# Performance work log

Hardware: AMD Instinct MI355X
Metric: run time of the kernel (lower is better)

Reference implementation:

```python
import jax, jax.numpy as jnp
from jax import lax

D_MODEL = 2048
BATCH = 2
SEQ = 8192
DEPTH = 1
DEC_BATCH = 16
DEC_SEQ = 16
PAST_LEN = 4096

FOX_HEADS = 8
FOX_HEAD_DIM = 128
FOX_WIDTH = FOX_HEADS * FOX_HEAD_DIM
FOX_SCALE = FOX_HEAD_DIM ** -0.5
Q_BLOCK = 128
FORGET_BIAS_INIT = 3.0
SGU_GROUPS = 8
SGU_CHUNK = 128
SGU_WIDTH = 1024
SGU_GROUP_DIM = SGU_WIDTH // SGU_GROUPS
PEER_HEADS = 8
PEER_N_KEYS = 128
PEER_N_EXPERTS = PEER_N_KEYS * PEER_N_KEYS
PEER_TOPK = 16
PEER_KEY_DIM = 256
PEER_BLOCK = 128
IN_WIDTH = 3 * FOX_WIDTH + FOX_HEADS + 2 * SGU_WIDTH + 2 * D_MODEL
RMS_EPS = 1e-6
NEG_INF = -1e30


def rms_norm(x, g):
    xf = x.astype(jnp.float32)
    y = xf * lax.rsqrt(jnp.mean(xf * xf, axis=-1, keepdims=True) + RMS_EPS)
    return (y * g.astype(jnp.float32)).astype(x.dtype)


def mixer_inputs(h, w_in, b_forget, q_norm_g, k_norm_g, v_norm_g):
    b, s, _ = h.shape
    z = h @ w_in
    o1 = FOX_WIDTH
    o2 = 2 * FOX_WIDTH
    o3 = 3 * FOX_WIDTH
    o4 = o3 + FOX_HEADS
    o5 = o4 + SGU_WIDTH
    o6 = o5 + SGU_WIDTH
    o7 = o6 + D_MODEL
    q, k, v, f, u_s, v_s, gate_a, gate_b = jnp.split(z, [o1, o2, o3, o4, o5, o6, o7], axis=-1)
    q = rms_norm(q.reshape(b, s, FOX_HEADS, FOX_HEAD_DIM), q_norm_g)
    k = rms_norm(k.reshape(b, s, FOX_HEADS, FOX_HEAD_DIM), k_norm_g)
    v = v.reshape(b, s, FOX_HEADS, FOX_HEAD_DIM)
    logf = jax.nn.log_sigmoid((f + b_forget).astype(jnp.float32))
    u_s = jax.nn.gelu(u_s)
    v_s = rms_norm(jax.nn.gelu(v_s), v_norm_g)
    return q, k, v, logf, u_s, v_s, gate_a, gate_b


def fox_block(q, fq, qpos, k, v, fk, kpos):
    logits = jnp.einsum('bqhd,bkhd->bhqk', q, k).astype(jnp.float32) * FOX_SCALE
    decay = jnp.transpose(fq, (0, 2, 1))[..., :, None] - jnp.transpose(fk, (0, 2, 1))[..., None, :]
    mask = kpos[None, :] <= qpos[:, None]
    logits = jnp.where(mask, logits + decay, NEG_INF)
    p = jax.nn.softmax(logits, axis=-1).astype(v.dtype)
    return jnp.einsum('bhqk,bkhd->bqhd', p, v)


def fox_prompt(q, k, v, logf):
    b, s = q.shape[0], q.shape[1]
    nb = s // Q_BLOCK
    fcum = jnp.cumsum(logf, axis=1)
    pos = jnp.arange(s)
    qb = q.reshape(b, nb, Q_BLOCK, FOX_HEADS, FOX_HEAD_DIM).swapaxes(0, 1)
    fb = fcum.reshape(b, nb, Q_BLOCK, FOX_HEADS).swapaxes(0, 1)
    pb = pos.reshape(nb, Q_BLOCK)
    out = lax.map(lambda a: fox_block(a[0], a[1], a[2], k, v, fcum, pos), (qb, fb, pb))
    return out.swapaxes(0, 1).reshape(b, s, FOX_WIDTH)


def fox_sample(q, k, v, logf, cache_k, cache_v, cache_logf):
    b, t = q.shape[0], q.shape[1]
    p = cache_k.shape[1]
    k_all = jnp.concatenate([cache_k.astype(k.dtype), k], axis=1)
    v_all = jnp.concatenate([cache_v.astype(v.dtype), v], axis=1)
    fcum = jnp.cumsum(jnp.concatenate([cache_logf.astype(jnp.float32), logf], axis=1), axis=1)
    kpos = jnp.arange(p + t)
    qpos = p + jnp.arange(t)
    out = fox_block(q, fcum[:, p:], qpos, k_all, v_all, fcum, kpos)
    return out.reshape(b, t, FOX_WIDTH)


def sgu_prompt(u, v, w_s, b_s):
    b, s, _ = u.shape
    nc = s // SGU_CHUNK
    vb = v.reshape(b, nc, SGU_CHUNK, SGU_GROUPS, SGU_GROUP_DIM)
    w = jnp.tril(w_s)
    mixed = jnp.einsum('gij,bnjgc->bnigc', w, vb) + jnp.transpose(b_s)[:, :, None].astype(v.dtype)
    return u * mixed.reshape(b, s, SGU_WIDTH)


def sgu_sample(u, v, w_s, b_s):
    b, t, _ = u.shape
    vb = v.reshape(b, t, SGU_GROUPS, SGU_GROUP_DIM)
    w = jnp.tril(w_s)[:, :t, :t]
    mixed = jnp.einsum('gij,bjgc->bigc', w, vb) + jnp.transpose(b_s[:, :t])[:, :, None].astype(v.dtype)
    return u * mixed.reshape(b, t, SGU_WIDTH)


def merge_branches(o_a, o_b, gate_a, gate_b, w_out_a, w_out_b, w_out):
    y = jax.nn.sigmoid(gate_a) * (o_a @ w_out_a) + jax.nn.sigmoid(gate_b) * (o_b @ w_out_b)
    return y @ w_out


def peer_ffn(xn, w_q, q_norm_g, sub_keys, table_u, table_v):
    b, s, d = xn.shape
    n = b * s
    xf = xn.reshape(n, d)
    pad = (-n) % PEER_BLOCK
    xf = jnp.pad(xf, ((0, pad), (0, 0)))
    blocks = xf.reshape(-1, PEER_BLOCK, d)

    def one_block(xb):
        q = rms_norm((xb @ w_q).reshape(-1, PEER_HEADS, PEER_KEY_DIM), q_norm_g)
        half = PEER_KEY_DIM // 2
        s1 = jnp.einsum('nhd,hkd->nhk', q[..., :half], sub_keys[:, 0]).astype(jnp.float32)
        s2 = jnp.einsum('nhd,hkd->nhk', q[..., half:], sub_keys[:, 1]).astype(jnp.float32)
        t1, i1 = lax.top_k(s1, PEER_TOPK)
        t2, i2 = lax.top_k(s2, PEER_TOPK)
        cand = (t1[..., :, None] + t2[..., None, :]).reshape(-1, PEER_HEADS, PEER_TOPK * PEER_TOPK)
        cidx = (i1[..., :, None] * PEER_N_KEYS + i2[..., None, :]).reshape(-1, PEER_HEADS, PEER_TOPK * PEER_TOPK)
        st, sel = lax.top_k(cand, PEER_TOPK)
        eidx = jnp.take_along_axis(cidx, sel, axis=-1)
        g = jax.nn.softmax(st, axis=-1)
        u_sel = jnp.take(table_u, eidx, axis=0)
        a = jax.nn.gelu(jnp.einsum('nd,nhkd->nhk', xb, u_sel).astype(jnp.float32))
        v_sel = jnp.take(table_v, eidx, axis=0)
        return jnp.einsum('nhk,nhkd->nd', (g * a).astype(xb.dtype), v_sel)

    y = lax.map(one_block, blocks).reshape(-1, d)[:n]
    return y.reshape(b, s, d)


def setup_inputs(seed: int = 0) -> dict:
    key = jax.random.key(seed)
    ks = jax.random.split(key, 22)
    L = DEPTH

    def nrm(k, shape, scale):
        return jax.random.normal(k, shape, jnp.float32) * scale

    return {
        'x_prompt': nrm(ks[0], (BATCH, SEQ, D_MODEL), 1.0),
        'x_sample': nrm(ks[1], (DEC_BATCH, DEC_SEQ, D_MODEL), 1.0),
        'cache_k': nrm(ks[2], (L, DEC_BATCH, PAST_LEN, FOX_HEADS, FOX_HEAD_DIM), 1.0),
        'cache_v': nrm(ks[3], (L, DEC_BATCH, PAST_LEN, FOX_HEADS, FOX_HEAD_DIM), 1.0),
        'cache_logf': jax.nn.log_sigmoid(FORGET_BIAS_INIT + nrm(ks[4], (L, DEC_BATCH, PAST_LEN, FOX_HEADS), 1.0)),
        'norm_mix_g': 1.0 + nrm(ks[5], (L, D_MODEL), 0.02),
        'w_in': nrm(ks[6], (L, D_MODEL, IN_WIDTH), D_MODEL ** -0.5),
        'b_forget': FORGET_BIAS_INIT + nrm(ks[7], (L, FOX_HEADS), 0.5),
        'q_norm_g': 1.0 + nrm(ks[8], (L, FOX_HEAD_DIM), 0.02),
        'k_norm_g': 1.0 + nrm(ks[9], (L, FOX_HEAD_DIM), 0.02),
        'v_norm_g': 1.0 + nrm(ks[10], (L, SGU_WIDTH), 0.02),
        'w_spatial': nrm(ks[11], (L, SGU_GROUPS, SGU_CHUNK, SGU_CHUNK), SGU_CHUNK ** -0.5),
        'b_spatial': 1.0 + nrm(ks[12], (L, SGU_GROUPS, SGU_CHUNK), 0.1),
        'w_out_a': nrm(ks[13], (L, FOX_WIDTH, D_MODEL), FOX_WIDTH ** -0.5),
        'w_out_b': nrm(ks[14], (L, SGU_WIDTH, D_MODEL), SGU_WIDTH ** -0.5),
        'w_out': nrm(ks[15], (L, D_MODEL, D_MODEL), D_MODEL ** -0.5),
        'norm_ffn_g': 1.0 + nrm(ks[16], (L, D_MODEL), 0.02),
        'w_peer_q': nrm(ks[17], (L, D_MODEL, PEER_HEADS * PEER_KEY_DIM), D_MODEL ** -0.5),
        'peer_q_norm_g': 1.0 + nrm(ks[18], (L, PEER_KEY_DIM), 0.02),
        'peer_sub_keys': nrm(ks[19], (L, PEER_HEADS, 2, PEER_N_KEYS, PEER_KEY_DIM // 2), (PEER_KEY_DIM // 2) ** -0.5),
        'peer_u': nrm(ks[20], (L, PEER_N_EXPERTS, D_MODEL), D_MODEL ** -0.5),
        'peer_v': nrm(ks[21], (L, PEER_N_EXPERTS, D_MODEL), 0.1),
    }


def reference(x_prompt, x_sample, cache_k, cache_v, cache_logf, norm_mix_g, w_in, b_forget,
              q_norm_g, k_norm_g, v_norm_g, w_spatial, b_spatial, w_out_a, w_out_b, w_out,
              norm_ffn_g, w_peer_q, peer_q_norm_g, peer_sub_keys, peer_u, peer_v):
    xp = x_prompt
    xs = x_sample
    kp_l, vp_l, fp_l = [], [], []
    ks_l, vs_l, fs_l, us_l = [], [], [], []
    for l in range(DEPTH):
        h = rms_norm(xp, norm_mix_g[l])
        q, k, v, logf, u_s, v_s, ga, gb = mixer_inputs(h, w_in[l], b_forget[l], q_norm_g[l], k_norm_g[l], v_norm_g[l])
        o_a = fox_prompt(q, k, v, logf)
        o_b = sgu_prompt(u_s, v_s, w_spatial[l], b_spatial[l])
        xp = xp + merge_branches(o_a, o_b, ga, gb, w_out_a[l], w_out_b[l], w_out[l])
        xp = xp + peer_ffn(rms_norm(xp, norm_ffn_g[l]), w_peer_q[l], peer_q_norm_g[l], peer_sub_keys[l], peer_u[l], peer_v[l])
        kp_l.append(k)
        vp_l.append(v)
        fp_l.append(logf)

        h = rms_norm(xs, norm_mix_g[l])
        q, k, v, logf, u_s, v_s, ga, gb = mixer_inputs(h, w_in[l], b_forget[l], q_norm_g[l], k_norm_g[l], v_norm_g[l])
        o_a = fox_sample(q, k, v, logf, cache_k[l], cache_v[l], cache_logf[l])
        o_b = sgu_sample(u_s, v_s, w_spatial[l], b_spatial[l])
        xs = xs + merge_branches(o_a, o_b, ga, gb, w_out_a[l], w_out_b[l], w_out[l])
        xs = xs + peer_ffn(rms_norm(xs, norm_ffn_g[l]), w_peer_q[l], peer_q_norm_g[l], peer_sub_keys[l], peer_u[l], peer_v[l])
        ks_l.append(k)
        vs_l.append(v)
        fs_l.append(logf)
        us_l.append(v_s)
    return (xp, xs, jnp.stack(kp_l), jnp.stack(vp_l), jnp.stack(fp_l),
            jnp.stack(ks_l), jnp.stack(vs_l), jnp.stack(fs_l), jnp.stack(us_l))
```

## Files before the change

### kernel.hip

```cpp
#include <hip/hip_runtime.h>
#include <hip/hip_bf16.h>
#include <hip/hip_cooperative_groups.h>
#include <cstdio>
#include <cstdint>
#include <cmath>
#define MK_LAUNCHES 1
namespace pg8 {
#define PG8_LAS __attribute__((address_space(3)))
typedef unsigned short bf16_t;
typedef short bf16x8 __attribute__((ext_vector_type(8)));
typedef float f32x4 __attribute__((ext_vector_type(4)));
typedef unsigned u32x4 __attribute__((ext_vector_type(4)));
constexpr int BM = 256, BK = 64, HALF = 128, HTB = HALF * BK * 2  , STAGE_BYTES = 8 * HTB, NXCD = 8, WGM = 8;

__host__ __device__ __forceinline__ int lds_byte(int r, int c) { const int st = (r >> 4) * 2 + (c >> 5), rr = r & 15, cc = c & 31, ob = rr * 64 + cc * 2; return st * 1024 + (ob ^ (((ob >> 9) & 1) << 5)); }
__host__ __device__ __forceinline__ void stage_rc(int b, int& R, int& C) { const int st = b / 1024, sb = b % 1024, swz = sb ^ (((sb >> 9) & 1) << 5); R = (st >> 1) * 16 + swz / 64; C = (st & 1) * 32 + (swz % 64) / 2; }
__host__ __device__ __forceinline__ int perm32(int rho) { const int n = rho >> 4, i = rho & 15; return 8 * (i >> 2) + 4 * n + (i & 3); }

struct Unit { int pm, pn; };
struct Gemm { const bf16_t* A; const bf16_t* Bt; int M, N, K; };

struct StaticOrder {
    int nM, nN, nwg, G, c;
    __host__ __device__ void init(int M, int N, int G_, int c_) { nM = M / BM; nN = N / BM; nwg = nM * nN; G = G_; c = c_; }
// ... 378 lines not shown
#undef KSWZ
#undef SBAR
}
#define GAS __attribute__((address_space(1)))
#define LAS __attribute__((address_space(3)))
typedef unsigned short hbf;
typedef unsigned v4u __attribute__((ext_vector_type(4)));
typedef unsigned v2u __attribute__((ext_vector_type(2)));
typedef float f32x4 __attribute__((ext_vector_type(4)));
typedef float f32x16 __attribute__((ext_vector_type(16)));
typedef short bf16x8 __attribute__((ext_vector_type(8)));
typedef __bf16 bf16x2_t __attribute__((ext_vector_type(2)));

constexpr int DM = 2048, NBATCH = 2, SEQ = 8192, DBATCH = 16, DSEQ = 16, PAST = 4096;
constexpr int MP = NBATCH * SEQ, MS = DBATCH * DSEQ, MT = MP + MS;
constexpr int FH = 8, FD = 128, FW = FH * FD, SGW = 1024, SGG = 8, SGC = 128;
constexpr int INW = 9224, NZ = 9216;
constexpr int PEH = 8, PEK = 128, PED = 256, NEXP = 16384;
constexpr float EPS = 1e-6f;
constexpr int SKEYS = PAST + DSEQ, SBP = 4128;
constexpr int NTM = MT / 256;
constexpr float LOG2E = 1.4426950408889634f;

constexpr size_t O_Y = 0, O_KP = (size_t)MT * DM, O_VP = O_KP + (size_t)MP * FW, O_LFP = O_VP + (size_t)MP * FW, O_KS = O_LFP + (size_t)MP * FH,
                 O_VS = O_KS + (size_t)MS * FW, O_LFS = O_VS + (size_t)MS * FW, O_SGV = O_LFS + (size_t)MS * FH, O_END = O_SGV + (size_t)MS * SGW;
static_assert(O_END == 68552704, "output map");

constexpr size_t MiB = 1u << 20;
constexpr size_t WS_CTL = 0, CTL_BYTES = 1 * MiB;
constexpr size_t WS_WIN = 2 * MiB, WS_WAB = 38 * MiB, WS_WO = 46 * MiB, WS_WPQ = 54 * MiB, WS_SK = 62 * MiB, WS_WSP = 62 * MiB + 512 * 1024;
constexpr size_t WS_TU = 64 * MiB, WS_TV = 128 * MiB, WS_H = 192 * MiB, WS_Q = 257 * MiB, WS_QS = 289 * MiB, WS_K = 290 * MiB, WS_V = 322 * MiB;
constexpr size_t WS_US = 354 * MiB, WS_VS = 387 * MiB, WS_GA = 420 * MiB, WS_GB = 485 * MiB, WS_OA = 550 * MiB, WS_OB = WS_OA + (size_t)MT * FW * 2;
constexpr size_t WS_Y = 615 * MiB, WS_XG = 680 * MiB, WS_QN = 745 * MiB, WS_EI = 810 * MiB, WS_GW = 819 * MiB, WS_PB = 828 * MiB, WS_SB = 829 * MiB;
constexpr size_t WS_VSSQ = 832 * MiB, WS_XSSQ = 834 * MiB, WS_END = 837 * MiB;
constexpr size_t WS_X1 = WS_H;
static_assert(WS_X1 + (size_t)MT * DM * 4 <= WS_US, "x1 overlay");
static_assert(WS_OB + (size_t)MT * FW * 2 <= WS_Y && WS_H + (size_t)MT * DM * 2 <= WS_Q && WS_WIN + (size_t)NZ * DM * 2 <= WS_WAB, "ws map");

constexpr int LDS_BYTES = 160 * 1024, LDS_STAT = 128 * 1024, LDS_XB = LDS_BYTES - 64;
constexpr int CW_BAR = 1024, CW_CHAIN = 5120, NCHAIN = 8; constexpr size_t CTL_ZERO = 32 * 1024;
constexpr int NTHREADS = 512, NWAVES = 8;

__device__ __forceinline__ float wave_sum(float v) {
#pragma unroll
    for (int o = 1; o < 64; o <<= 1) v += __shfl_xor(v, o);
    return v;
}
#define DPP_STEP(v, ctrl, rmask) ((v) + __builtin_bit_cast(float, __builtin_amdgcn_update_dpp(0, __builtin_bit_cast(int, (v)), (ctrl), (rmask), 0xF, false)))
__device__ __forceinline__ float wave_sum_dpp(float v) {
    v = DPP_STEP(v, 0xB1, 0xF);
    v = DPP_STEP(v, 0x4E, 0xF);
    v = DPP_STEP(v, 0x141, 0xF);
    v = DPP_STEP(v, 0x140, 0xF);
    v = DPP_STEP(v, 0x142, 0xA);
    v = DPP_STEP(v, 0x143, 0xC);
    return __builtin_bit_cast(float, __builtin_amdgcn_readlane(__builtin_bit_cast(int, v), 63));
}
__device__ __forceinline__ unsigned pk2(float lo, float hi) { unsigned r; asm volatile("v_cvt_pk_bf16_f32 %0, %1, %2" : "=v"(r) : "v"(lo), "v"(hi)); return r; }
__device__ __forceinline__ float bflo(unsigned u) { return __uint_as_float(u << 16); }
__device__ __forceinline__ float bfhi(unsigned u) { return __uint_as_float(u & 0xffff0000u); }
__device__ __forceinline__ float gelu_tanh(float x) {
    const float u = 0.7978845608028654f * (x + 0.044715f * x * x * x);
    return x * __builtin_amdgcn_rcpf(1.0f + __builtin_amdgcn_exp2f(-2.0f * LOG2E * u));
}
__device__ __forceinline__ float sigmoidf_(float x) { return __builtin_amdgcn_rcpf(1.0f + __builtin_amdgcn_exp2f(-LOG2E * x)); }
__device__ __forceinline__ float log_sigmoid(float z) { return fminf(z, 0.f) - log1pf(expf(-fabsf(z))); }

struct Frame {
    LAS unsigned char* lds; unsigned char* lds_g;
    int tid, lane, wave, G, vcu, probe;
    const float* const* in;
    float* out; unsigned char* ws;
};
__device__ __forceinline__ const float* xrow(const Frame& F, int m) { return m < MP ? F.in[0] + (size_t)m * DM : F.in[1] + (size_t)(m - MP) * DM; }

__device__ __forceinline__ void p0_transpose_item(const float* W, int ldw, int K, hbf* WT, int nblk, int nsplit, int nskip, LAS float* scr, int item, int lane, const float* kg = nullptr) {
    const int kb = item / nblk, nb = item % nblk, k0 = 64 * kb, n0 = 32 * nb, s0 = n0 + (n0 >= nsplit ? nskip : 0);
#pragma unroll 8
    for (int i = 0; i < 32; ++i) { const int kk = 2 * i + (lane >> 5); float wv = W[(size_t)(k0 + kk) * ldw + s0 + (lane & 31)]; if (kg) wv *= kg[k0 + kk]; scr[kk * 33 + (lane & 31)] = wv; }
    asm volatile("s_waitcnt lgkmcnt(0)" ::: "memory");
    const int c = lane & 7;
#pragma unroll
    for (int j = 0; j < 4; ++j) { const int n = (lane >> 3) + 8 * j; const LAS float* s = scr + (8 * c) * 33 + n;
        v4u o; o.x = pk2(s[0 * 33], s[1 * 33]); o.y = pk2(s[2 * 33], s[3 * 33]); o.z = pk2(s[4 * 33], s[5 * 33]); o.w = pk2(s[6 * 33], s[7 * 33]);
        *(v4u*)(WT + (size_t)(n0 + n) * K + k0 + 8 * c) = o; }
    asm volatile("s_waitcnt lgkmcnt(0)" ::: "memory");
}
__device__ __forceinline__ void cvt8(const float* src, hbf* dst, size_t i8) {
    const f32x4 a = *(const f32x4*)(src + i8 * 8), b = *(const f32x4*)(src + i8 * 8 + 4);
    v4u o; o.x = pk2(a[0], a[1]); o.y = pk2(a[2], a[3]); o.z = pk2(b[0], b[1]); o.w = pk2(b[2], b[3]);
    *(v4u*)(dst + i8 * 8) = o;
}
__device__ __forceinline__ unsigned pk8_fp4(f32x4 a, f32x4 b, float sc) {
    unsigned p = 0;
    p = __builtin_amdgcn_cvt_scalef32_pk_fp4_f32(p, a[0] * sc, a[1] * sc, 1.0f, 0); p = __builtin_amdgcn_cvt_scalef32_pk_fp4_f32(p, a[2] * sc, a[3] * sc, 1.0f, 1);
    p = __builtin_amdgcn_cvt_scalef32_pk_fp4_f32(p, b[0] * sc, b[1] * sc, 1.0f, 2); p = __builtin_amdgcn_cvt_scalef32_pk_fp4_f32(p, b[2] * sc, b[3] * sc, 1.0f, 3);
    return p;
}
__device__ __forceinline__ void cvt32_fp4(const float* src, unsigned char* dst, size_t i32, float sc) {
    const f32x4* s4 = (const f32x4*)(src + i32 * 32);
    v4u o; o.x = pk8_fp4(s4[0], s4[1], sc); o.y = pk8_fp4(s4[2], s4[3], sc); o.z = pk8_fp4(s4[4], s4[5], sc); o.w = pk8_fp4(s4[6], s4[7], sc);
    *(v4u*)(dst + i32 * 16) = o;
}
constexpr int P0_I_IN = (DM / 64) * (NZ / 32), P0_I_A = (FW / 64) * (DM / 32), P0_I_O = (DM / 64) * (DM / 32);
#define P0_LATE_OK(F) ((F).G == 256)
__device__ __forceinline__ void late_weights(const Frame& F, LAS float* scr, int gw, int NGW) {
    constexpr int I_A = P0_I_A, I_O = P0_I_O;
    for (int it = gw; it < 2 * I_A + 2 * I_O; it += NGW) {
        int r = it;
        if (r < I_A) { p0_transpose_item(F.in[13], DM, FW, (hbf*)(F.ws + WS_WAB), DM / 32, 1 << 30, 0, scr, r, F.lane); continue; } r -= I_A;
        if (r < I_A) { p0_transpose_item(F.in[14], DM, FW, (hbf*)(F.ws + WS_WAB) + (size_t)DM * FW, DM / 32, 1 << 30, 0, scr, r, F.lane); continue; } r -= I_A;
        if (r < I_O) { p0_transpose_item(F.in[15], DM, DM, (hbf*)(F.ws + WS_WO), DM / 32, 1 << 30, 0, scr, r, F.lane); continue; } r -= I_O;
        p0_transpose_item(F.in[17], DM, DM, (hbf*)(F.ws + WS_WPQ), DM / 32, 1 << 30, 0, scr, r, F.lane, F.in[16]);
    }
}
__device__ __forceinline__ void phase0(const Frame& F) {
    LAS float* Wf = (LAS float*)F.lds;
    for (int k = F.tid; k < DM; k += NTHREADS) {
        const f32x4 a = *(const f32x4*)(F.in[6] + (size_t)k * INW + 3 * FW), b = *(const f32x4*)(F.in[6] + (size_t)k * INW + 3 * FW + 4);
        Wf[0 * DM + k] = a[0]; Wf[1 * DM + k] = a[1]; Wf[2 * DM + k] = a[2]; Wf[3 * DM + k] = a[3];
        Wf[4 * DM + k] = b[0]; Wf[5 * DM + k] = b[1]; Wf[6 * DM + k] = b[2]; Wf[7 * DM + k] = b[3];
    }
    __syncthreads();
    const int gw = F.vcu * NWAVES + F.wave, NGW = F.G * NWAVES;
    hbf* H = (hbf*)(F.ws + WS_H);
    for (int m = gw; m < MT; m += NGW) {
        const f32x4* xr = (const f32x4*)xrow(F, m) + F.lane;
        f32x4 v[8]; float ss = 0.f;
#pragma unroll
        for (int j = 0; j < 8; ++j) { v[j] = xr[64 * j]; ss += (v[j][0] * v[j][0] + v[j][1] * v[j][1]) + (v[j][2] * v[j][2] + v[j][3] * v[j][3]); }
        const float rstd = 1.0f / sqrtf(wave_sum_dpp(ss) * (1.0f / DM) + EPS);
        float fl[8];
#pragma unroll
        for (int q = 0; q < 8; ++q) fl[q] = 0.f;
#pragma unroll
        for (int j = 0; j < 8; ++j) {
            const f32x4 g = ((const f32x4*)F.in[5])[64 * j + F.lane];
            v[j] = v[j] * rstd * g;
            v2u o; o.x = pk2(v[j][0], v[j][1]); o.y = pk2(v[j][2], v[j][3]);
            *(v2u*)(H + (size_t)m * DM + 4 * (64 * j + F.lane)) = o;
#pragma unroll
            for (int q = 0; q < 8; ++q) { const f32x4 w = *(const LAS f32x4*)(Wf + q * DM + 4 * (64 * j + F.lane)); fl[q] += (v[j][0] * w[0] + v[j][1] * w[1]) + (v[j][2] * w[2] + v[j][3] * w[3]); }
        }
        float mine = 0.f;
#pragma unroll
        for (int q = 0; q < 8; ++q) { const float s = wave_sum_dpp(fl[q]); if (F.lane == q) mine = s; }
        if (F.lane < 8) { const float lf = log_sigmoid(mine + F.in[7][F.lane]);
            if (m < MP) F.out[O_LFP + (size_t)m * FH + F.lane] = lf; else F.out[O_LFS + (size_t)(m - MP) * FH + F.lane] = lf; }
    }
    LAS float* scr = (LAS float*)(F.lds + 65536 + F.wave * 8448);
    for (int it = gw + (MT - gw + NGW - 1) / NGW * NGW - MT; it < P0_I_IN; it += NGW) p0_transpose_item(F.in[6], INW, DM, (hbf*)(F.ws + WS_WIN), NZ / 32, 3 * FW, 8, scr, it, F.lane);
    if (!P0_LATE_OK(F)) late_weights(F, scr, gw, NGW);
    const size_t gt = (size_t)F.vcu * NTHREADS + F.tid, NGT = (size_t)F.G * NTHREADS;
    for (size_t i = gt; i < (size_t)PEH * 2 * PEK * 128 / 8; i += NGT) cvt8(F.in[19], (hbf*)(F.ws + WS_SK), i);
    for (size_t i = gt; i < (size_t)SGG * SGC * SGC / 8; i += NGT) {
        const int row = (int)((i * 8) / SGC) % SGC, c0 = (int)((i * 8) % SGC);
        const f32x4 a = *(const f32x4*)(F.in[11] + i * 8), b = *(const f32x4*)(F.in[11] + i * 8 + 4);
        float t[8] = {a[0], a[1], a[2], a[3], b[0], b[1], b[2], b[3]};
#pragma unroll
        for (int e = 0; e < 8; ++e) if (c0 + e > row) t[e] = 0.f;
        v4u o; o.x = pk2(t[0], t[1]); o.y = pk2(t[2], t[3]); o.z = pk2(t[4], t[5]); o.w = pk2(t[6], t[7]);
        *(v4u*)((hbf*)(F.ws + WS_WSP) + i * 8) = o;
    }
}

__device__ __forceinline__ void convert_tables(const Frame& F, int rank, int nranks, size_t lo = 0, size_t hi = (size_t)NEXP * DM / 32) {
    const size_t gt = (size_t)rank * NTHREADS + F.tid, NGT = (size_t)nranks * NTHREADS;
    for (size_t i = lo + gt; i < hi; i += NGT) { cvt32_fp4(F.in[20], F.ws + WS_TU, i, 64.f); cvt32_fp4(F.in[21], F.ws + WS_TV, i, 16.f); }
}
constexpr int CW_CV = 6400, CW_P7 = 6464, CV_CHUNK = 1024;
__device__ __forceinline__ void convert_tables_dyn(const Frame& F, size_t lo) {
    constexpr size_t HI = (size_t)NEXP * DM / 32;
    LAS int* slot = (LAS int*)(F.lds + 64);
    unsigned* ctr = (unsigned*)(F.ws + WS_CTL) + CW_CV;
    __syncthreads();
    if (F.tid == 0) slot[0] = (int)atomicAdd(ctr, 1u);
    __syncthreads();
    int c = __builtin_amdgcn_readfirstlane(slot[0]), par = 1;
    while (lo + (size_t)c * CV_CHUNK < HI) {
        unsigned nx = 0; if (F.tid == 0) nx = atomicAdd(ctr, 1u);
        const size_t base = lo + (size_t)c * CV_CHUNK;
#pragma unroll
        for (int k = 0; k < CV_CHUNK / NTHREADS; ++k) { const size_t i = base + k * NTHREADS + F.tid; if (i < HI) { cvt32_fp4(F.in[20], F.ws + WS_TU, i, 64.f); cvt32_fp4(F.in[21], F.ws + WS_TV, i, 16.f); } }
        if (F.tid == 0) slot[par] = (int)nx;
// ... 21 lines not shown
        float s = 0.f;
        for (int i = 0; i < 64; ++i) s += lf[(size_t)(ch * 64 + i) * FH + h];
        part[ch * 8 + h] = s; __syncthreads();
        float suf = 0.f; for (int c = ch + 1; c < 64; ++c) suf += part[c * 8 + h];
        for (int i = 63; i >= 0; --i) { sb[ch * 64 + i] = suf; suf += lf[(size_t)(ch * 64 + i) * FH + h]; }
        if (ch == 0) { const float* ln = F.out + O_LFS + (size_t)bb * DSEQ * FH; float a = 0.f;
            for (int i = 0; i < DSEQ; ++i) { a += ln[i * FH + h]; sb[PAST + i] = -a; }
            for (int i = DSEQ; i < SBP - PAST; ++i) sb[PAST + i] = 0.f; }
        __syncthreads();
    }
}
#define XB_TMO      128
#define XB_XCNT(j)  (256  + 64 * (j))
#define XB_XSUB(j)  (1280 + 64 * (j))
#define XB_XGEN(j)  (2304 + 64 * (j))
#define XB_TOP      3328
#define XB_TOPGEN   3392
#define XCD_BAR_WORDS 3456
#define XB_SPIN_CAP (1u << 18)

__device__ __forceinline__ unsigned xb_ld(unsigned* p)              { return __hip_atomic_load(p, __ATOMIC_RELAXED, __HIP_MEMORY_SCOPE_AGENT); }
__device__ __forceinline__ unsigned xb_add(unsigned* p, unsigned v) { return __hip_atomic_fetch_add(p, v, __ATOMIC_RELAXED, __HIP_MEMORY_SCOPE_AGENT); }
__device__ __forceinline__ unsigned xb_xcc_id() { return (unsigned)__builtin_amdgcn_s_getreg((3 << 11) | 20) & 0xFu; }
#define XB_SPIN(cond, bar) do { unsigned _sp = 0; while (cond) { __builtin_amdgcn_s_sleep(1); \
    if ((++_sp & 255u) == 0u) { if (xb_ld(&(bar)[XB_TMO])) break; if (_sp > XB_SPIN_CAP) { atomicAdd(&(bar)[XB_TMO], 1u); break; } } } } while (0)

struct XcdBarrier {
    unsigned* bar; unsigned x;
    volatile LAS unsigned* st;
};

__device__ __forceinline__ XcdBarrier xcd_barrier_post(unsigned* bar, volatile LAS unsigned* st) {
    XcdBarrier b; b.bar = bar; b.x = xb_xcc_id(); b.st = st;
    if (threadIdx.x == 0) st[2] = xb_add(&bar[XB_XCNT(b.x)], 1u);
    return b;
}
__device__ __forceinline__ void xcd_barrier_complete(unsigned* bar, unsigned x, unsigned& nloc, unsigned& nx) {
    const unsigned G = gridDim.x * gridDim.y * gridDim.z;
    unsigned sum, cnt, mine, sp = 0u;
    for (;;) {
        sum = 0u; cnt = 0u; mine = 0u;
#pragma unroll
        for (unsigned j = 0; j < 16; ++j) { const unsigned c = xb_ld(&bar[XB_XCNT(j)]); sum += c; cnt += (c > 0u) ? 1u : 0u; mine = (j == x) ? c : mine; }
        if (sum == G) break;
        __builtin_amdgcn_s_sleep(1);
        if ((++sp & 255u) == 0u) { if (xb_ld(&bar[XB_TMO])) break; if (sp > XB_SPIN_CAP) { atomicAdd(&bar[XB_TMO], 1u); break; } }
    }
    nloc = mine > 0u ? mine : 1u; nx = cnt > 0u ? cnt : 1u;
}

__device__ __forceinline__ void xcd_barrier(const XcdBarrier& b) {
    asm volatile("s_waitcnt vmcnt(0)" ::: "memory");
    __syncthreads();
    if (threadIdx.x == 0) {
        unsigned* bar = b.bar;
        __builtin_amdgcn_s_waitcnt(0);
        unsigned nloc = b.st[0], nx = b.st[1];
        if (nloc == 0u) { xcd_barrier_complete(bar, b.x, nloc, nx); b.st[0] = nloc; b.st[1] = nx; }
        const unsigned old = xb_add(&bar[XB_XSUB(b.x)], 1u);
        const unsigned gen = old / nloc;
        if (old + 1u == (gen + 1u) * nloc) {
            __builtin_amdgcn_fence(__ATOMIC_RELEASE, "agent");
            asm volatile("s_waitcnt vmcnt(0)" ::: "memory");
            const unsigned og = xb_add(&bar[XB_TOP], 1u);
            const unsigned tg = og / nx;
            if (og + 1u == (tg + 1u) * nx) xb_add(&bar[XB_TOPGEN], 1u);
            else XB_SPIN(xb_ld(&bar[XB_TOPGEN]) == tg, bar);
// ... 150 lines not shown
    __device__ __forceinline__ bool next(int i, pg8::Unit& u) const {
        if (!chain) return so.next(i, u);
        if (i > 0) return false; u.pm = NTM - 1; u.pn = ci; return true;
    }
    __device__ __forceinline__ void a_ready(const pg8::Unit&) const {}
    __device__ __forceinline__ void done(const pg8::Unit&) const {}
};
struct EpiMerge {
    static constexpr bool PERM = true, AFTER_DRAIN = false;
    const hbf *GA, *GB; hbf* Y;
    __device__ __forceinline__ void operator()(const pg8::f32x4 (&acc)[2][2][4][2], const pg8::Unit& u, int wr, int wc, int fr, int fq) const {
        const bool isb = u.pn >= 8; const int pm = isb ? u.pm - NTM : u.pm, pn = u.pn & 7; const hbf* G = isb ? GB : GA;
#pragma unroll
        for (int ai = 0; ai < 2; ++ai)
#pragma unroll
            for (int m = 0; m < 4; ++m) {
                const int tok = pm * 256 + ai * 128 + wr * 64 + m * 16 + fr;
#pragma unroll
                for (int bj = 0; bj < 2; ++bj) {
                    const size_t off = (size_t)tok * DM + pn * 256 + bj * 128 + wc * 32 + 8 * fq;
                    const v4u g = *(const v4u*)(G + off);
                    const f32x4 a = acc[ai][bj][m][0], b = acc[ai][bj][m][1];
                    float v[8] = {a[0] * bflo(g.x), a[1] * bfhi(g.x), a[2] * bflo(g.y), a[3] * bfhi(g.y), b[0] * bflo(g.z), b[1] * bfhi(g.z), b[2] * bflo(g.w), b[3] * bfhi(g.w)};
                    if (isb) { const v4u y = *(const v4u*)(Y + off);
                        v[0] += bflo(y.x); v[1] += bfhi(y.x); v[2] += bflo(y.y); v[3] += bfhi(y.y); v[4] += bflo(y.z); v[5] += bfhi(y.z); v[6] += bflo(y.w); v[7] += bfhi(y.w); }
                    *(v4u*)(Y + off) = pack8f(v);
                }
            }
    }
};

struct EpiOut {
    static constexpr bool PERM = true, AFTER_DRAIN = false;
    const float *xp, *xs; hbf* XB; float* XSSQ;
    __device__ __forceinline__ void operator()(const pg8::f32x4 (&acc)[2][2][4][2], const pg8::Unit& u, int wr, int wc, int fr, int fq) const {
#pragma unroll
        for (int ai = 0; ai < 2; ++ai)
#pragma unroll
            for (int m = 0; m < 4; ++m) {
                const int tok = u.pm * 256 + ai * 128 + wr * 64 + m * 16 + fr;
                const float* xr = tok < MP ? xp + (size_t)tok * DM : xs + (size_t)(tok - MP) * DM;
                float ss = 0.f;
#pragma unroll
                for (int bj = 0; bj < 2; ++bj) {
                    const int col = u.pn * 256 + bj * 128 + wc * 32 + 8 * fq;
                    const f32x4 a = acc[ai][bj][m][0] + *(const f32x4*)(xr + col), b = acc[ai][bj][m][1] + *(const f32x4*)(xr + col + 4);
                    ss += (a[0] * a[0] + a[1] * a[1]) + (a[2] * a[2] + a[3] * a[3]) + (b[0] * b[0] + b[1] * b[1]) + (b[2] * b[2] + b[3] * b[3]);
                    const float v[8] = {a[0], a[1], a[2], a[3], b[0], b[1], b[2], b[3]};
                    *(v4u*)(XB + (size_t)tok * DM + col) = pack8f(v);
                }
                ss += __shfl_xor(ss, 16); ss += __shfl_xor(ss, 32);
                if (fq == 0) XSSQ[(size_t)tok * 32 + u.pn * 4 + wc] = ss;
            }
    }
};

struct EpiPeerQ {
    static constexpr bool PERM = true, AFTER_DRAIN = false;
    const float* XSSQ; const float* pqg; hbf* QN; LAS float* P;
    __device__ __forceinline__ void operator()(const pg8::f32x4 (&acc)[2][2][4][2], const pg8::Unit& u, int wr, int wc, int fr, int fq) const {
        LAS float* R = P + 2048;
        const int tid = threadIdx.x;
        if (tid < 256) { const f32x4* s = (const f32x4*)(XSSQ + (size_t)(u.pm * 256 + tid) * 32); float t = 0.f;
#pragma unroll
            for (int k = 0; k < 8; ++k) { const f32x4 q = s[k]; t += (q[0] + q[1]) + (q[2] + q[3]); }
            R[tid] = 1.0f / sqrtf(t * (1.0f / DM) + EPS); }
#pragma unroll
        for (int ai = 0; ai < 2; ++ai)
#pragma unroll
            for (int m = 0; m < 4; ++m)
#pragma unroll
                for (int bj = 0; bj < 2; ++bj) {
                    const f32x4 a = acc[ai][bj][m][0], b = acc[ai][bj][m][1];
                    float s = (a[0] * a[0] + a[1] * a[1]) + (a[2] * a[2] + a[3] * a[3]) + (b[0] * b[0] + b[1] * b[1]) + (b[2] * b[2] + b[3] * b[3]);
                    s += __shfl_xor(s, 16); s += __shfl_xor(s, 32);
                    const int rl = ai * 128 + wr * 64 + m * 16 + fr;
                    if (fq == 0) P[rl * 8 + bj * 4 + wc] = s;
                    asm volatile("" ::: "memory");
                }
// ... 544 lines not shown
        __syncthreads();
        return;
    }
#ifdef PROBE_P7MASK
    float* orow = (F0.probe ? (float*)(F.ws + WS_H) : F.out + O_Y) + (size_t)tok * DM + 32 * F.lane;
#else
    float* orow = F.out + O_Y + (size_t)tok * DM + 32 * F.lane;
#endif
    const hbf* xrow1 = (const hbf*)(F.ws + WS_XG) + (size_t)tok * DM + 32 * F.lane;
#pragma unroll
    for (int k = 0; k < 4; ++k) { const v4u w = *(const v4u*)(xrow1 + 8 * k);
        const f32x4 a = (f32x4){bflo(w.x), bfhi(w.x), bflo(w.y), bfhi(w.y)} + (f32x4){acc2[4 * k].x, acc2[4 * k].y, acc2[4 * k + 1].x, acc2[4 * k + 1].y};
        const f32x4 b = (f32x4){bflo(w.z), bfhi(w.z), bflo(w.w), bfhi(w.w)} + (f32x4){acc2[4 * k + 2].x, acc2[4 * k + 2].y, acc2[4 * k + 3].x, acc2[4 * k + 3].y};
        *(f32x4*)(orow + 8 * k) = a; *(f32x4*)(orow + 8 * k + 4) = b; }
}
#ifndef MK_LAUNCHES
#define MK_LAUNCHES 1
#endif
constexpr int NPHASE = 8;
struct Args { const float* in[22]; float* out; unsigned char* ws; int ph_lo, ph_hi, attn_w, attn_skv, q_lo, q_hi; };

__global__ void __launch_bounds__(NTHREADS, 2) fox_sgu_peer_fwd(Args args) {
    extern __shared__ __attribute__((aligned(16))) unsigned char lds[];
#define MKFRAME() Frame F; { int t_ = threadIdx.x; asm volatile("" : "+v"(t_)); F.lds = (LAS unsigned char*)lds; F.lds_g = lds; F.tid = t_; F.lane = t_ & 63; F.wave = __builtin_amdgcn_readfirstlane(t_ >> 6); \
        F.G = gridDim.x; F.probe = args.q_lo == 999; const int bx_ = blockIdx.x; F.vcu = (F.G % 8 == 0) ? (bx_ % 8) * (F.G / 8) + bx_ / 8 : bx_; F.in = args.in; unsigned long long w_ = (unsigned long long)args.ws, o_ = (unsigned long long)args.out; asm volatile("" : "+s"(w_), "+s"(o_)); F.out = (float*)(GAS float*)o_; F.ws = (unsigned char*)(GAS unsigned char*)w_; } \
        unsigned char* ws = F.ws; LAS float* stat = (LAS float*)(F.lds + LDS_STAT); (void)stat; (void)ws
    const int lo = args.ph_lo, hi = args.ph_hi;
#ifndef PH_MASK
#define PH_MASK 0xff
#endif
#define IN(k) (((PH_MASK >> (k)) & 1) && lo <= (k) && (k) < hi)
#if MK_LAUNCHES == 1
    volatile LAS unsigned* xb_st = (volatile LAS unsigned*)((LAS unsigned char*)lds + LDS_XB);
    if (threadIdx.x == 0) { xb_st[0] = 0u; xb_st[1] = 0u; xb_st[3] = blockIdx.x; }
    __syncthreads();
    (void)xcd_barrier_post((unsigned*)(args.ws + WS_CTL) + CW_BAR, xb_st);
#define XBAR() do { XcdBarrier bar_; bar_.bar = (unsigned*)(args.ws + WS_CTL) + CW_BAR; bar_.x = xb_xcc_id(); bar_.st = xb_st; xcd_barrier(bar_); } while (0)
#define SEAM(k) do { if (IN(k) && IN((k) + 1)) XBAR(); } while (0)
#else
#define XBAR() do { } while (0)
#define SEAM(k) do { } while (0)
#endif
#ifndef PROBE_REP
#define PROBE_REP (-1)
#endif
#define REPS(k) for (int rep_ = 0; rep_ < ((PROBE_REP == (k)) ? 2 : 1); ++rep_)

    if (lo < 0) cooperative_groups::this_grid().sync();
    if (IN(0)) REPS(0) { if (rep_) XBAR(); MKFRAME(); phase0(F); __syncthreads(); }
    SEAM(0);
#if MK_LAUNCHES == 1
    if (IN(0) && IN(1)) {
        if (threadIdx.x == 0 && gridDim.x == 256) { unsigned* bar_ = (unsigned*)(args.ws + WS_CTL) + CW_BAR; bool ok_ = true;
            for (unsigned j = 0; j < 8; ++j) ok_ = ok_ && (xb_ld(&bar_[XB_XCNT(j)]) == 32u);
            const unsigned x_ = xb_xcc_id();
            if (ok_ && x_ < 8u && xb_st[2] < 32u) xb_st[3] = xb_st[2] * 8u + x_; }
        __syncthreads();
    }
#endif
#define VB() ((int)__builtin_amdgcn_readfirstlane((int)xb_st[3]))
    if (IN(1)) REPS(1) {
        if (rep_) XBAR();
        MKFRAME();
        for (int u = blockIdx.x; u < NBATCH + DBATCH; u += F.G) phase1_scan(F, u);
#ifndef P1_SKEW_NUM
#define P1_SKEW_NUM 0
#endif
#ifndef P1_SKEW_GROUPS
#define P1_SKEW_GROUPS 2
#endif
        constexpr size_t CV_ALL = (size_t)NEXP * DM / 32, CV_UNIT = CV_ALL * P1_SKEW_NUM / 100 / 512 * 512;
        constexpr int SKG = 4;
        const bool skew = F.G == 256 && P1_SKEW_NUM > 0;
        const int vb1 = VB();
        if (P0_LATE_OK(F) && (vb1 & 4) && vb1 >= 40) { late_weights(F, (LAS float*)(F.lds + F.wave * 8448), (int)((((vb1 - 40) >> 3) << 2) | (vb1 & 3)) * NWAVES + F.wave, 108 * NWAVES); __syncthreads(); }
        if (skew && blockIdx.x >= 40) { const int xcd = blockIdx.x & 7, g = xcd & 3;
            if (g) convert_tables(F, (int)((((blockIdx.x - 40) >> 3) << 1) | (xcd >> 2)), 54, CV_UNIT * (size_t)(g * (g - 1) / 2), CV_UNIT * (size_t)(g * (g + 1) / 2)); }
        const size_t cv_lo = skew ? CV_UNIT * (size_t)(SKG * (SKG - 1) / 2) : 0;
        pg8::Gemm g{(const pg8::bf16_t*)(ws + WS_H), (const pg8::bf16_t*)(ws + WS_WIN), MT, NZ, DM};
        pg8::StaticOrder S; S.init(MT, NZ, F.G, vb1);
        EpiIn E{(hbf*)(ws + WS_Q), (hbf*)(ws + WS_QS), (hbf*)(ws + WS_K), (hbf*)(ws + WS_V), (hbf*)(ws + WS_US), (hbf*)(ws + WS_VS), (hbf*)(ws + WS_GA), (hbf*)(ws + WS_GB),
                F.out, (float*)(ws + WS_VSSQ), F.in[8], F.in[9], stat, args.q_lo == 777 ? 1 : 0};
        pg8::gemm_phase<EpiIn, pg8::StaticOrder, true, true>(F.lds, g, S, E);
        __syncthreads();
        { const int nlast = (MT / 256) * (NZ / 256) % F.G;
#ifdef CV_STATIC
          if (nlast == 0 || nlast * 2 > F.G) convert_tables(F, (int)blockIdx.x, F.G, cv_lo); else if ((int)blockIdx.x >= nlast) convert_tables(F, (int)blockIdx.x - nlast, F.G - nlast, cv_lo); }
#else
          (void)nlast; convert_tables_dyn(F, cv_lo); }
#endif
    }
    SEAM(1);
#ifdef NO_AS
#define AS_CALL(u) do { } while (0)
#else
#define AS_CALL(u) attn_sample_unit(F, u)
#endif
#ifdef NO_SGU
#define SGU_CALL(u) do { } while (0)
#else
#define SGU_CALL(u) do { } while (0)
#endif
    if (IN(2)) REPS(2) {
        if (rep_) XBAR();
        MKFRAME();
        {
            using namespace attn;
            const float thr_raw = attn_skip_threshold(F);
            char* ldsg = (char*)F.lds_g; float* bias_lds = (float*)(ldsg + ATT_BIAS_OFF);
            int item = p2_pop(F);
            const int qlo_ = args.q_lo, qhi_ = args.q_hi;
            while (item < Q_SAMPLE) { if (item >= qlo_ && item < qhi_) attn_sample_unit(F, item); item = p2_pop(F); }
            while (item < Q_SAMPLE + Q_PROMPT) {
                if (item < qlo_ || item >= qhi_) { item = p2_pop(F); continue; }
                const BlockRef<bf16, bf16> cur = attn_prompt_ref(F, item - Q_SAMPLE, thr_raw);
                Seam<bf16> S;
                causal_swa_prime<bf16, bf16>(cur, args.attn_w, ldsg, S);
                causal_swa_block<bf16, bf16>(cur, cur, args.attn_skv, args.attn_w, ldsg, S, bias_lds);
                item = p2_pop(F);
            }
#define P2_POP_AHEAD(CALL) do { unsigned nx_ = 0; if (F.tid == 0) nx_ = atomicAdd((unsigned*)(ws + WS_CTL) + CW_Q, 1u); CALL; \
        LAS int* slot_ = (LAS int*)(F.lds + LDS_POP) + 1; if (F.tid == 0) *slot_ = (int)nx_; __syncthreads(); item = __builtin_amdgcn_readfirstlane(*slot_); __syncthreads(); } while (0)
            while (item < Q_SGP) P2_POP_AHEAD(sgu_sample_unit(F, item - Q_SGS));
            while (item < Q_END) P2_POP_AHEAD(sgu_prompt_unit(F, item - Q_SGP));
#undef P2_POP_AHEAD
        }
    }
    SEAM(2);
    const bool whole = (lo <= 3 && hi >= 8 && ((PH_MASK >> 3) & 0x1f) == 0x1f) && gridDim.x > NCHAIN;
    const int ci = (int)blockIdx.x - ((int)gridDim.x - NCHAIN);
    {
        const int ntm = whole ? (false ? 1 : NTM - 1) : NTM;
#define PSEAM(k) SEAM(k)
        if (IN(3)) {
            MKFRAME();
            pg8::Gemm g{(const pg8::bf16_t*)(ws + WS_OA), (const pg8::bf16_t*)(ws + WS_WAB), 2 * MT, 2 * DM, FW};
            MergeOrder S{false ? NCHAIN : F.G, false ? ci : VB(), false ? (NTM - 1) * 8 : 0, ntm * 8 + (false ? (NTM - 1) * 8 : 0)};
            EpiMerge E{(const hbf*)(ws + WS_GA), (const hbf*)(ws + WS_GB), (hbf*)(ws + WS_Y)};
            pg8::gemm_phase<EpiMerge, MergeOrder, true, true>(F.lds, g, S, E);
            __syncthreads();
        }
        PSEAM(3);
        if (IN(4)) {
            MKFRAME();
            pg8::Gemm g{(const pg8::bf16_t*)(ws + WS_Y), (const pg8::bf16_t*)(ws + WS_WO), MT, DM, DM};
            TileOrder S; S.so.init(ntm * 256, DM, F.G, VB()); S.chain = false; S.ci = ci;
            EpiOut E{F.in[0], F.in[1], (hbf*)(ws + WS_XG), (float*)(ws + WS_XSSQ)};
            pg8::gemm_phase<EpiOut, TileOrder, true, true>(F.lds, g, S, E);
            __syncthreads();
        }
        PSEAM(4);
        if (IN(5)) {
            MKFRAME();
            pg8::Gemm g{(const pg8::bf16_t*)(ws + WS_XG), (const pg8::bf16_t*)(ws + WS_WPQ), MT, DM, DM};
            TileOrder S; S.so.init(ntm * 256, DM, F.G, VB()); S.chain = false; S.ci = ci;
            EpiPeerQ E{(const float*)(ws + WS_XSSQ), F.in[18], (hbf*)(ws + WS_QN), stat};
            pg8::gemm_phase<EpiPeerQ, TileOrder, true, true>(F.lds, g, S, E);
            asm volatile("s_waitcnt vmcnt(0)" ::: "memory"); __syncthreads();
            if (IN(6)) { pg8::Unit u_; for (int i = 0; S.next(i, u_); ++i) peer_topk_unit(F, u_.pm * PEH + u_.pn); }
        }
        else if (IN(6)) { MKFRAME(); for (int u = blockIdx.x; u < ntm * PEH; u += F.G) peer_topk_unit(F, u); }
        PSEAM(6);
#undef PSEAM
    }
    if (whole && ci >= 0) {
        const int ntm = whole ? (true ? 1 : NTM - 1) : NTM;
        unsigned chain_round = 0u;
#define PSEAM(k) do { chain_barrier((unsigned*)(args.ws + WS_CTL) + CW_CHAIN, chain_round); ++chain_round; } while (0)
        if (IN(3)) {
            MKFRAME();
            pg8::Gemm g{(const pg8::bf16_t*)(ws + WS_OA), (const pg8::bf16_t*)(ws + WS_WAB), 2 * MT, 2 * DM, FW};
            MergeOrder S{true ? NCHAIN : F.G, true ? ci : (int)blockIdx.x, true ? (NTM - 1) * 8 : 0, ntm * 8 + (true ? (NTM - 1) * 8 : 0)};
            EpiMerge E{(const hbf*)(ws + WS_GA), (const hbf*)(ws + WS_GB), (hbf*)(ws + WS_Y)};
            pg8::gemm_phase<EpiMerge, MergeOrder, true, true>(F.lds, g, S, E);
            __syncthreads();
        }
        PSEAM(3);
        if (IN(4)) {
            MKFRAME();
            pg8::Gemm g{(const pg8::bf16_t*)(ws + WS_Y), (const pg8::bf16_t*)(ws + WS_WO), MT, DM, DM};
            TileOrder S; S.so.init(ntm * 256, DM, F.G, (int)blockIdx.x); S.chain = true; S.ci = ci;
            EpiOut E{F.in[0], F.in[1], (hbf*)(ws + WS_XG), (float*)(ws + WS_XSSQ)};
            pg8::gemm_phase<EpiOut, TileOrder, true, true>(F.lds, g, S, E);
            __syncthreads();
        }
        PSEAM(4);
        if (IN(5)) {
            MKFRAME();
            pg8::Gemm g{(const pg8::bf16_t*)(ws + WS_XG), (const pg8::bf16_t*)(ws + WS_WPQ), MT, DM, DM};
            TileOrder S; S.so.init(ntm * 256, DM, F.G, (int)blockIdx.x); S.chain = true; S.ci = ci;
            EpiPeerQ E{(const float*)(ws + WS_XSSQ), F.in[18], (hbf*)(ws + WS_QN), stat};
            pg8::gemm_phase<EpiPeerQ, TileOrder, true, true>(F.lds, g, S, E);
            asm volatile("s_waitcnt vmcnt(0)" ::: "memory"); __syncthreads();
            if (IN(6)) peer_topk_unit(F, (NTM - 1) * PEH + ci);
        }
        PSEAM(6);
#undef PSEAM
    }
#ifndef P7_SPLIT_EXTRA
#define P7_SPLIT_EXTRA 0
#endif
    if (IN(7)) {
        MKFRAME();
#ifdef PROBE_MICRO
        if (F.probe) {
            unsigned x = (unsigned)F.tid * 2654435761u + 12345u; unsigned long long w2 = 0x3f8000003f800000ull; unsigned wh = 0x3c003c00u;
            unsigned long long a[16]; unsigned ah[16];
#pragma unroll
            for (int k = 0; k < 16; ++k) { a[k] = 0ull; ah[k] = 0u; }
#pragma unroll 1
            for (int it = 0; it < 4096; ++it) {
#pragma unroll
                for (int k = 0; k < 16; ++k) {
#if PROBE_MICRO == 1
                    unsigned long long p; asm volatile("v_cvt_scalef32_pk_f32_fp4 %0, %1, 1.0" : "=v"(p) : "v"(x)); asm volatile("v_pk_fma_f32 %0, %1, %2, %0" : "+v"(a[k]) : "v"(p), "v"(w2));
// ... 74 lines not shown
```

Measured before the change: 2.022 ms.

## Fold RMSNorm gain into w_in and reconstruct residual from bf16 normalized rows

```diff
diff --git a/kernel.hip b/kernel.hip
--- a/kernel.hip
+++ b/kernel.hip
@@ -434,9 +434,10 @@
 constexpr size_t WS_TU = 64 * MiB, WS_TV = 128 * MiB, WS_H = 192 * MiB, WS_Q = 257 * MiB, WS_QS = 289 * MiB, WS_K = 290 * MiB, WS_V = 322 * MiB;
 constexpr size_t WS_US = 354 * MiB, WS_VS = 387 * MiB, WS_GA = 420 * MiB, WS_GB = 485 * MiB, WS_OA = 550 * MiB, WS_OB = WS_OA + (size_t)MT * FW * 2;
 constexpr size_t WS_Y = 615 * MiB, WS_XG = 680 * MiB, WS_QN = 745 * MiB, WS_EI = 810 * MiB, WS_GW = 819 * MiB, WS_PB = 828 * MiB, WS_SB = 829 * MiB;
-constexpr size_t WS_VSSQ = 832 * MiB, WS_XSSQ = 834 * MiB, WS_END = 837 * MiB;
+constexpr size_t WS_VSSQ = 832 * MiB, WS_XSSQ = 834 * MiB, WS_RS0 = 836 * MiB + 512 * 1024, WS_END = 837 * MiB;
 constexpr size_t WS_X1 = WS_H;
 static_assert(WS_X1 + (size_t)MT * DM * 4 <= WS_US, "x1 overlay");
+static_assert(WS_XSSQ + (size_t)MT * 32 * 4 <= WS_RS0 && WS_RS0 + (size_t)MT * 4 <= WS_END, "ws tail");
 static_assert(WS_OB + (size_t)MT * FW * 2 <= WS_Y && WS_H + (size_t)MT * DM * 2 <= WS_Q && WS_WIN + (size_t)NZ * DM * 2 <= WS_WAB, "ws map");
 
 constexpr int LDS_BYTES = 160 * 1024, LDS_STAT = 128 * 1024, LDS_XB = LDS_BYTES - 64;
@@ -479,12 +480,13 @@
 __device__ __forceinline__ void p0_transpose_item(const float* W, int ldw, int K, hbf* WT, int nblk, int nsplit, int nskip, LAS float* scr, int item, int lane, const float* kg = nullptr) {
     const int kb = item / nblk, nb = item % nblk, k0 = 64 * kb, n0 = 32 * nb, s0 = n0 + (n0 >= nsplit ? nskip : 0);
 #pragma unroll 8
-    for (int i = 0; i < 32; ++i) { const int kk = 2 * i + (lane >> 5); float wv = W[(size_t)(k0 + kk) * ldw + s0 + (lane & 31)]; if (kg) wv *= kg[k0 + kk]; scr[kk * 33 + (lane & 31)] = wv; }
+    for (int i = 0; i < 32; ++i) { const int kk = 2 * i + (lane >> 5); scr[kk * 33 + (lane & 31)] = W[(size_t)(k0 + kk) * ldw + s0 + (lane & 31)]; }
     asm volatile("s_waitcnt lgkmcnt(0)" ::: "memory");
     const int c = lane & 7;
+    f32x4 ka = {1.f, 1.f, 1.f, 1.f}, kb4 = ka; if (kg) { ka = *(const f32x4*)(kg + k0 + 8 * c); kb4 = *(const f32x4*)(kg + k0 + 8 * c + 4); }
 #pragma unroll
     for (int j = 0; j < 4; ++j) { const int n = (lane >> 3) + 8 * j; const LAS float* s = scr + (8 * c) * 33 + n;
-        v4u o; o.x = pk2(s[0 * 33], s[1 * 33]); o.y = pk2(s[2 * 33], s[3 * 33]); o.z = pk2(s[4 * 33], s[5 * 33]); o.w = pk2(s[6 * 33], s[7 * 33]);
+        v4u o; o.x = pk2(s[0 * 33] * ka[0], s[1 * 33] * ka[1]); o.y = pk2(s[2 * 33] * ka[2], s[3 * 33] * ka[3]); o.z = pk2(s[4 * 33] * kb4[0], s[5 * 33] * kb4[1]); o.w = pk2(s[6 * 33] * kb4[2], s[7 * 33] * kb4[3]);
         *(v4u*)(WT + (size_t)(n0 + n) * K + k0 + 8 * c) = o; }
     asm volatile("s_waitcnt lgkmcnt(0)" ::: "memory");
 }
@@ -538,20 +540,22 @@
 #pragma unroll
         for (int j = 0; j < 8; ++j) {
             const f32x4 g = ((const f32x4*)F.in[5])[64 * j + F.lane];
-            v[j] = v[j] * rstd * g;
+            v[j] = v[j] * rstd;
             v2u o; o.x = pk2(v[j][0], v[j][1]); o.y = pk2(v[j][2], v[j][3]);
             *(v2u*)(H + (size_t)m * DM + 4 * (64 * j + F.lane)) = o;
+            v[j] = v[j] * g;
 #pragma unroll
             for (int q = 0; q < 8; ++q) { const f32x4 w = *(const LAS f32x4*)(Wf + q * DM + 4 * (64 * j + F.lane)); fl[q] += (v[j][0] * w[0] + v[j][1] * w[1]) + (v[j][2] * w[2] + v[j][3] * w[3]); }
         }
         float mine = 0.f;
 #pragma unroll
         for (int q = 0; q < 8; ++q) { const float s = wave_sum_dpp(fl[q]); if (F.lane == q) mine = s; }
-        if (F.lane < 8) { const float lf = log_sigmoid(mine + F.in[7][F.lane]);
+        if (F.lane < 8) { if (F.lane == 0) ((float*)(F.ws + WS_RS0))[m] = 1.0f / rstd;
+            const float lf = log_sigmoid(mine + F.in[7][F.lane]);
             if (m < MP) F.out[O_LFP + (size_t)m * FH + F.lane] = lf; else F.out[O_LFS + (size_t)(m - MP) * FH + F.lane] = lf; }
     }
     LAS float* scr = (LAS float*)(F.lds + 65536 + F.wave * 8448);
-    for (int it = gw + (MT - gw + NGW - 1) / NGW * NGW - MT; it < P0_I_IN; it += NGW) p0_transpose_item(F.in[6], INW, DM, (hbf*)(F.ws + WS_WIN), NZ / 32, 3 * FW, 8, scr, it, F.lane);
+    for (int it = gw + (MT - gw + NGW - 1) / NGW * NGW - MT; it < P0_I_IN; it += NGW) p0_transpose_item(F.in[6], INW, DM, (hbf*)(F.ws + WS_WIN), NZ / 32, 3 * FW, 8, scr, it, F.lane, F.in[5]);
     if (!P0_LATE_OK(F)) late_weights(F, scr, gw, NGW);
     const size_t gt = (size_t)F.vcu * NTHREADS + F.tid, NGT = (size_t)F.G * NTHREADS;
     for (size_t i = gt; i < (size_t)PEH * 2 * PEK * 128 / 8; i += NGT) cvt8(F.in[19], (hbf*)(F.ws + WS_SK), i);
@@ -639,7 +643,7 @@
 
 __device__ __forceinline__ XcdBarrier xcd_barrier_post(unsigned* bar, volatile LAS unsigned* st) {
     XcdBarrier b; b.bar = bar; b.x = xb_xcc_id(); b.st = st;
-    if (threadIdx.x == 0) st[2] = xb_add(&bar[XB_XCNT(b.x)], 1u);
+    if (threadIdx.x == 0) (void)xb_add(&bar[XB_XCNT(b.x)], 1u);
     return b;
 }
 __device__ __forceinline__ void xcd_barrier_complete(unsigned* bar, unsigned x, unsigned& nloc, unsigned& nx) {
@@ -856,19 +860,19 @@
 
 struct EpiOut {
     static constexpr bool PERM = true, AFTER_DRAIN = false;
-    const float *xp, *xs; hbf* XB; float* XSSQ;
+    const hbf* XH; const float* RMS; hbf* XB; float* XSSQ;
     __device__ __forceinline__ void operator()(const pg8::f32x4 (&acc)[2][2][4][2], const pg8::Unit& u, int wr, int wc, int fr, int fq) const {
 #pragma unroll
         for (int ai = 0; ai < 2; ++ai)
 #pragma unroll
             for (int m = 0; m < 4; ++m) {
                 const int tok = u.pm * 256 + ai * 128 + wr * 64 + m * 16 + fr;
-                const float* xr = tok < MP ? xp + (size_t)tok * DM : xs + (size_t)(tok - MP) * DM;
-                float ss = 0.f;
+                float ss = 0.f; const float rms = RMS[tok];
 #pragma unroll
                 for (int bj = 0; bj < 2; ++bj) {
                     const int col = u.pn * 256 + bj * 128 + wc * 32 + 8 * fq;
-                    const f32x4 a = acc[ai][bj][m][0] + *(const f32x4*)(xr + col), b = acc[ai][bj][m][1] + *(const f32x4*)(xr + col + 4);
+                    const v4u xh = *(const v4u*)(XH + (size_t)tok * DM + col);
+                    const f32x4 a = acc[ai][bj][m][0] + (f32x4){bflo(xh.x), bfhi(xh.x), bflo(xh.y), bfhi(xh.y)} * rms, b = acc[ai][bj][m][1] + (f32x4){bflo(xh.z), bfhi(xh.z), bflo(xh.w), bfhi(xh.w)} * rms;
                     ss += (a[0] * a[0] + a[1] * a[1]) + (a[2] * a[2] + a[3] * a[3]) + (b[0] * b[0] + b[1] * b[1]) + (b[2] * b[2] + b[3] * b[3]);
                     const float v[8] = {a[0], a[1], a[2], a[3], b[0], b[1], b[2], b[3]};
                     *(v4u*)(XB + (size_t)tok * DM + col) = pack8f(v);
@@ -1479,7 +1483,7 @@
 #define IN(k) (((PH_MASK >> (k)) & 1) && lo <= (k) && (k) < hi)
 #if MK_LAUNCHES == 1
     volatile LAS unsigned* xb_st = (volatile LAS unsigned*)((LAS unsigned char*)lds + LDS_XB);
-    if (threadIdx.x == 0) { xb_st[0] = 0u; xb_st[1] = 0u; xb_st[3] = blockIdx.x; }
+    if (threadIdx.x == 0) { xb_st[0] = 0u; xb_st[1] = 0u; }
     __syncthreads();
     (void)xcd_barrier_post((unsigned*)(args.ws + WS_CTL) + CW_BAR, xb_st);
 #define XBAR() do { XcdBarrier bar_; bar_.bar = (unsigned*)(args.ws + WS_CTL) + CW_BAR; bar_.x = xb_xcc_id(); bar_.st = xb_st; xcd_barrier(bar_); } while (0)
@@ -1496,16 +1500,6 @@
     if (lo < 0) cooperative_groups::this_grid().sync();
     if (IN(0)) REPS(0) { if (rep_) XBAR(); MKFRAME(); phase0(F); __syncthreads(); }
     SEAM(0);
-#if MK_LAUNCHES == 1
-    if (IN(0) && IN(1)) {
-        if (threadIdx.x == 0 && gridDim.x == 256) { unsigned* bar_ = (unsigned*)(args.ws + WS_CTL) + CW_BAR; bool ok_ = true;
-            for (unsigned j = 0; j < 8; ++j) ok_ = ok_ && (xb_ld(&bar_[XB_XCNT(j)]) == 32u);
-            const unsigned x_ = xb_xcc_id();
-            if (ok_ && x_ < 8u && xb_st[2] < 32u) xb_st[3] = xb_st[2] * 8u + x_; }
-        __syncthreads();
-    }
-#endif
-#define VB() ((int)__builtin_amdgcn_readfirstlane((int)xb_st[3]))
     if (IN(1)) REPS(1) {
         if (rep_) XBAR();
         MKFRAME();
@@ -1519,13 +1513,12 @@
         constexpr size_t CV_ALL = (size_t)NEXP * DM / 32, CV_UNIT = CV_ALL * P1_SKEW_NUM / 100 / 512 * 512;
         constexpr int SKG = 4;
         const bool skew = F.G == 256 && P1_SKEW_NUM > 0;
-        const int vb1 = VB();
-        if (P0_LATE_OK(F) && (vb1 & 4) && vb1 >= 40) { late_weights(F, (LAS float*)(F.lds + F.wave * 8448), (int)((((vb1 - 40) >> 3) << 2) | (vb1 & 3)) * NWAVES + F.wave, 108 * NWAVES); __syncthreads(); }
+        if (P0_LATE_OK(F) && (blockIdx.x & 4) && blockIdx.x >= 40) { late_weights(F, (LAS float*)(F.lds + F.wave * 8448), (int)((((blockIdx.x - 40) >> 3) << 2) | (blockIdx.x & 3)) * NWAVES + F.wave, 108 * NWAVES); __syncthreads(); }
         if (skew && blockIdx.x >= 40) { const int xcd = blockIdx.x & 7, g = xcd & 3;
             if (g) convert_tables(F, (int)((((blockIdx.x - 40) >> 3) << 1) | (xcd >> 2)), 54, CV_UNIT * (size_t)(g * (g - 1) / 2), CV_UNIT * (size_t)(g * (g + 1) / 2)); }
         const size_t cv_lo = skew ? CV_UNIT * (size_t)(SKG * (SKG - 1) / 2) : 0;
         pg8::Gemm g{(const pg8::bf16_t*)(ws + WS_H), (const pg8::bf16_t*)(ws + WS_WIN), MT, NZ, DM};
-        pg8::StaticOrder S; S.init(MT, NZ, F.G, vb1);
+        pg8::StaticOrder S; S.init(MT, NZ, F.G, (int)blockIdx.x);
         EpiIn E{(hbf*)(ws + WS_Q), (hbf*)(ws + WS_QS), (hbf*)(ws + WS_K), (hbf*)(ws + WS_V), (hbf*)(ws + WS_US), (hbf*)(ws + WS_VS), (hbf*)(ws + WS_GA), (hbf*)(ws + WS_GB),
                 F.out, (float*)(ws + WS_VSSQ), F.in[8], F.in[9], stat, args.q_lo == 777 ? 1 : 0};
         pg8::gemm_phase<EpiIn, pg8::StaticOrder, true, true>(F.lds, g, S, E);
@@ -1582,7 +1575,7 @@
         if (IN(3)) {
             MKFRAME();
             pg8::Gemm g{(const pg8::bf16_t*)(ws + WS_OA), (const pg8::bf16_t*)(ws + WS_WAB), 2 * MT, 2 * DM, FW};
-            MergeOrder S{false ? NCHAIN : F.G, false ? ci : VB(), false ? (NTM - 1) * 8 : 0, ntm * 8 + (false ? (NTM - 1) * 8 : 0)};
+            MergeOrder S{false ? NCHAIN : F.G, false ? ci : (int)blockIdx.x, false ? (NTM - 1) * 8 : 0, ntm * 8 + (false ? (NTM - 1) * 8 : 0)};
             EpiMerge E{(const hbf*)(ws + WS_GA), (const hbf*)(ws + WS_GB), (hbf*)(ws + WS_Y)};
             pg8::gemm_phase<EpiMerge, MergeOrder, true, true>(F.lds, g, S, E);
             __syncthreads();
@@ -1591,8 +1584,8 @@
         if (IN(4)) {
             MKFRAME();
             pg8::Gemm g{(const pg8::bf16_t*)(ws + WS_Y), (const pg8::bf16_t*)(ws + WS_WO), MT, DM, DM};
-            TileOrder S; S.so.init(ntm * 256, DM, F.G, VB()); S.chain = false; S.ci = ci;
-            EpiOut E{F.in[0], F.in[1], (hbf*)(ws + WS_XG), (float*)(ws + WS_XSSQ)};
+            TileOrder S; S.so.init(ntm * 256, DM, F.G, (int)blockIdx.x); S.chain = false; S.ci = ci;
+            EpiOut E{(const hbf*)(ws + WS_H), (const float*)(ws + WS_RS0), (hbf*)(ws + WS_XG), (float*)(ws + WS_XSSQ)};
             pg8::gemm_phase<EpiOut, TileOrder, true, true>(F.lds, g, S, E);
             __syncthreads();
         }
@@ -1600,7 +1593,7 @@
         if (IN(5)) {
             MKFRAME();
             pg8::Gemm g{(const pg8::bf16_t*)(ws + WS_XG), (const pg8::bf16_t*)(ws + WS_WPQ), MT, DM, DM};
-            TileOrder S; S.so.init(ntm * 256, DM, F.G, VB()); S.chain = false; S.ci = ci;
+            TileOrder S; S.so.init(ntm * 256, DM, F.G, (int)blockIdx.x); S.chain = false; S.ci = ci;
             EpiPeerQ E{(const float*)(ws + WS_XSSQ), F.in[18], (hbf*)(ws + WS_QN), stat};
             pg8::gemm_phase<EpiPeerQ, TileOrder, true, true>(F.lds, g, S, E);
             asm volatile("s_waitcnt vmcnt(0)" ::: "memory"); __syncthreads();
@@ -1627,7 +1620,7 @@
             MKFRAME();
             pg8::Gemm g{(const pg8::bf16_t*)(ws + WS_Y), (const pg8::bf16_t*)(ws + WS_WO), MT, DM, DM};
             TileOrder S; S.so.init(ntm * 256, DM, F.G, (int)blockIdx.x); S.chain = true; S.ci = ci;
-            EpiOut E{F.in[0], F.in[1], (hbf*)(ws + WS_XG), (float*)(ws + WS_XSSQ)};
+            EpiOut E{(const hbf*)(ws + WS_H), (const float*)(ws + WS_RS0), (hbf*)(ws + WS_XG), (float*)(ws + WS_XSSQ)};
             pg8::gemm_phase<EpiOut, TileOrder, true, true>(F.lds, g, S, E);
             __syncthreads();
         }
```

New measurement: 1.975 ms. -2.3%, faster.
